# Optimization experiments

Hardware: AMD Instinct MI355X
Metric: run time of the kernel (lower is better)

The kernel has to match this reference:

```python
import jax, jax.numpy as jnp
from jax import lax

D_MODEL = 1024
BATCH = 16
SEQ = 4096
DEPTH = 2

N_EVEN = (DEPTH + 1) // 2
N_ODD = DEPTH // 2
D_FF = 4 * D_MODEL
NORM_EPS = 1e-6
CHUNK = 128

RWKV_WIDTH = D_MODEL // 2
RWKV_HEAD_DIM = 64
RWKV_HEADS = RWKV_WIDTH // RWKV_HEAD_DIM
DECAY_LORA = 64
ICL_LORA = 64
GATE_LORA = 128
RWKV_GN_EPS = 64e-5
RWKV_COLS = 3 * RWKV_WIDTH + DECAY_LORA + ICL_LORA + GATE_LORA

RET_WIDTH = D_MODEL - RWKV_WIDTH
RET_HEADS = 4
RET_HEAD_DIM = RET_WIDTH // RET_HEADS
ROPE_BASE = 10000.0
RET_COLS = 4 * RET_WIDTH
AB_COLS = RWKV_COLS + RET_COLS

MLSTM_HEADS = 8
MLSTM_QK_DIM = D_MODEL // 2 // MLSTM_HEADS
MLSTM_V_DIM = D_MODEL // MLSTM_HEADS
MLSTM_CONV = 4
GATE_SOFTCAP = 15.0
MLSTM_QK_COLS = 2 * MLSTM_HEADS * MLSTM_QK_DIM
C_COLS = MLSTM_QK_COLS + 2 * D_MODEL + 2 * MLSTM_HEADS


F32 = jnp.float32


def rms_norm(x, g):
    xf = x.astype(F32)
    y = xf * lax.rsqrt(jnp.mean(xf * xf, axis=-1, keepdims=True) + NORM_EPS)
    return (y * g.astype(F32)).astype(x.dtype)


def token_shift(x):
    return jnp.pad(x, ((0, 0), (1, 0), (0, 0)))[:, :-1]


def split_heads(x, n_heads):
    return x.reshape(x.shape[:-1] + (n_heads, x.shape[-1] // n_heads))


def rwkv7_scan(r, decay, k, v, a, b):
    bsz, _, n_heads, n = r.shape
    xs = tuple(jnp.moveaxis(t, 1, 0) for t in (r, decay, k, v, a, b))

    def step(state, inp):
        r_t, w_t, k_t, v_t, a_t, b_t = inp
        sa = jnp.einsum('bhij,bhj->bhi', state, a_t)
        state = (state * w_t[:, :, None, :] + sa[..., None] * b_t[:, :, None, :]
                 + v_t[..., None] * k_t[:, :, None, :])
        return state, jnp.einsum('bhij,bhj->bhi', state, r_t)

    s0 = jnp.zeros((bsz, n_heads, n, n), F32)
    _, y = lax.scan(step, s0, xs)
    return jnp.moveaxis(y, 0, 1)


def rwkv7_group(p, mu, w0, w_up, a0, a_up, g_up, k_k, k_a, r_k, ln_w, ln_b):
    bsz, seq, _ = p.shape
    p = p + (token_shift(p) - p) * mu
    cuts = [RWKV_WIDTH, 2 * RWKV_WIDTH, 3 * RWKV_WIDTH,
            3 * RWKV_WIDTH + DECAY_LORA, 3 * RWKV_WIDTH + DECAY_LORA + ICL_LORA]
    r, k, v, w_lo, a_lo, g_lo = jnp.split(p, cuts, axis=-1)
    w = -jax.nn.softplus(-(w0 + jnp.tanh(w_lo) @ w_up)) - 0.5
    decay = jnp.exp(-jnp.exp(w.astype(F32)))
    a = jax.nn.sigmoid(a0 + a_lo @ a_up)
    g = jax.nn.sigmoid(g_lo) @ g_up
    kk = split_heads((k * k_k).astype(F32), RWKV_HEADS)
    kk = kk * lax.rsqrt(jnp.maximum(jnp.sum(kk * kk, -1, keepdims=True), 1e-24))
    k = k * (1.0 + (a - 1.0) * k_a)
    rh, kh, vh, ah = [split_heads(t.astype(F32), RWKV_HEADS) for t in (r, k, v, a)]
    dh = split_heads(decay, RWKV_HEADS)
    y = rwkv7_scan(rh, dh, kh, vh, -kk, kk * ah)
    mean = jnp.mean(y, -1, keepdims=True)
    var = jnp.mean(jnp.square(y - mean), -1, keepdims=True)
    y = (y - mean) * lax.rsqrt(var + RWKV_GN_EPS)
    y = y.reshape(bsz, seq, RWKV_WIDTH) * ln_w + ln_b
    bonus = jnp.sum(rh * kh * r_k, -1, keepdims=True) * vh
    y = (y + bonus.reshape(bsz, seq, RWKV_WIDTH)) * g
    return y.astype(p.dtype)


def rotary(x, pos):
    d = x.shape[-1]
    inv = ROPE_BASE ** (-jnp.arange(0, d, 2, dtype=F32) / d)
    ang = pos[:, None] * inv[None, :]
    cos = jnp.cos(ang)[None, :, None, :]
    sin = jnp.sin(ang)[None, :, None, :]
    x1, x2 = x[..., : d // 2], x[..., d // 2:]
    return jnp.concatenate([x1 * cos - x2 * sin, x1 * sin + x2 * cos], axis=-1)


def chunk_bthd(x):
    bsz, seq, h, d = x.shape
    return x.reshape(bsz, seq // CHUNK, CHUNK, h, d).transpose(1, 0, 3, 2, 4)


def unchunk_bthd(x):
    nc, bsz, h, l, d = x.shape
    return x.transpose(1, 0, 3, 2, 4).reshape(bsz, nc * l, h, d)


def retention_chunkwise(q, k, v):
    bsz, _, n_heads, d = q.shape
    log_gamma = jnp.log1p(-jnp.exp2(-5.0 - jnp.arange(n_heads, dtype=F32)))
    idx = jnp.arange(CHUNK, dtype=F32)
    rel = idx[:, None] - idx[None, :]
    causal = rel >= 0
    decay_mat = jnp.where(causal[None], jnp.exp(log_gamma[:, None, None] * jnp.where(causal, rel, 0.0)[None]), 0.0)
    q_decay = jnp.exp(log_gamma[:, None] * (idx + 1.0)[None])
    k_decay = jnp.exp(log_gamma[:, None] * (CHUNK - 1.0 - idx)[None])
    chunk_decay = jnp.exp(log_gamma * CHUNK)

    def step(state, inp):
        qc, kc, vc = inp
        s = jnp.einsum('bhld,bhmd->bhlm', qc, kc) * decay_mat
        o = (jnp.einsum('bhlm,bhme->bhle', s, vc)
             + jnp.einsum('bhld,bhde->bhle', qc, state) * q_decay[None, :, :, None])
        state = (state * chunk_decay[None, :, None, None]
                 + jnp.einsum('bhmd,bhme->bhde', kc * k_decay[None, :, :, None], vc))
        return state, o

    s0 = jnp.zeros((bsz, n_heads, d, d), F32)
    _, o = lax.scan(step, s0, (chunk_bthd(q), chunk_bthd(k), chunk_bthd(v)))
    return unchunk_bthd(o)


def retention_group(p, pos):
    bsz, seq, _ = p.shape
    q, k, v, g = jnp.split(p, 4, axis=-1)
    q = rotary(split_heads(q.astype(F32), RET_HEADS), pos)
    k = rotary(split_heads(k.astype(F32), RET_HEADS), pos) * (RET_HEAD_DIM ** -0.5)
    v = split_heads(v.astype(F32), RET_HEADS)
    o = retention_chunkwise(q, k, v)
    o = o * lax.rsqrt(jnp.mean(o * o, -1, keepdims=True) + NORM_EPS)
    y = o.reshape(bsz, seq, RET_WIDTH) * jax.nn.silu(g.astype(F32))
    return y.astype(p.dtype)


def causal_depthwise_conv(x, w, b):
    n_taps = w.shape[0]
    seq = x.shape[1]
    xp = jnp.pad(x, ((0, 0), (n_taps - 1, 0), (0, 0)))
    return sum(xp[:, j:j + seq] * w[j] for j in range(n_taps)) + b


def to_chunks(x):
    bsz, h, seq = x.shape[:3]
    x = x.reshape((bsz, h, seq // CHUNK, CHUNK) + x.shape[3:])
    return jnp.moveaxis(x, 2, 0)


def from_chunks(x):
    x = jnp.moveaxis(x, 0, 2)
    return x.reshape(x.shape[:2] + (x.shape[2] * x.shape[3],) + x.shape[4:])


def mlstm_chunkwise(q, k, v, log_i, log_f):
    bsz, n_heads, _, dk = q.shape
    dv = v.shape[-1]
    causal = jnp.tril(jnp.ones((CHUNK, CHUNK), bool))

    def step(carry, inp):
        c_st, n_st, m_st = carry
        qc, kc, vc, li, lf = inp
        b = jnp.cumsum(lf, axis=-1)
        log_d = jnp.where(causal, b[..., :, None] - b[..., None, :] + li[..., None, :], -jnp.inf)
        log_inter = b + m_st[..., None]
        m_t = jnp.maximum(jnp.max(log_d, axis=-1), log_inter)
        s = jnp.einsum('bhld,bhsd->bhls', qc, kc) * jnp.exp(log_d - m_t[..., None])
        inter = jnp.exp(log_inter - m_t)
        num = (jnp.einsum('bhls,bhse->bhle', s, vc)
               + inter[..., None] * jnp.einsum('bhld,bhde->bhle', qc, c_st))
        den = jnp.sum(s, axis=-1) + inter * jnp.einsum('bhld,bhd->bhl', qc, n_st)
        h = num / jnp.maximum(jnp.abs(den), jnp.exp(-m_t))[..., None]
        b_end = b[..., -1]
        log_w = b_end[..., None] - b + li
        m_new = jnp.maximum(b_end + m_st, jnp.max(log_w, axis=-1))
        kw = kc * jnp.exp(log_w - m_new[..., None])[..., None]
        carry_scale = jnp.exp(b_end + m_st - m_new)
        c_st = carry_scale[..., None, None] * c_st + jnp.einsum('bhsd,bhse->bhde', kw, vc)
        n_st = carry_scale[..., None] * n_st + jnp.sum(kw, axis=2)
        return (c_st, n_st, m_new), h

    carry0 = (jnp.zeros((bsz, n_heads, dk, dv), F32),
              jnp.zeros((bsz, n_heads, dk), F32),
              jnp.zeros((bsz, n_heads), F32))
    xs = (to_chunks(q), to_chunks(k), to_chunks(v), to_chunks(log_i), to_chunks(log_f))
    _, h = lax.scan(step, carry0, xs)
    return from_chunks(h)


def softcap(x):
    return GATE_SOFTCAP * jnp.tanh(x / GATE_SOFTCAP)


def mlstm_group(p, conv_w, conv_b, i_bias, f_bias, norm_w):
    bsz, seq, _ = p.shape
    cuts = [MLSTM_QK_COLS, MLSTM_QK_COLS + D_MODEL, MLSTM_QK_COLS + 2 * D_MODEL,
            MLSTM_QK_COLS + 2 * D_MODEL + MLSTM_HEADS]
    qk, v, o, i_pre, f_pre = jnp.split(p, cuts, axis=-1)
    qk = jax.nn.silu(causal_depthwise_conv(qk, conv_w, conv_b))
    q, k = jnp.split(qk.astype(F32), 2, axis=-1)
    q = split_heads(q, MLSTM_HEADS).transpose(0, 2, 1, 3)
    k = split_heads(k, MLSTM_HEADS).transpose(0, 2, 1, 3) * (MLSTM_QK_DIM ** -0.5)
    vh = split_heads(v.astype(F32), MLSTM_HEADS).transpose(0, 2, 1, 3)
    log_i = softcap((i_pre + i_bias).astype(F32)).transpose(0, 2, 1)
    log_f = jax.nn.log_sigmoid(softcap((f_pre + f_bias).astype(F32))).transpose(0, 2, 1)
    h = mlstm_chunkwise(q, k, vh, log_i, log_f).transpose(0, 2, 1, 3)
    h = h * lax.rsqrt(jnp.mean(h * h, -1, keepdims=True) + NORM_EPS)
    h = h * norm_w.astype(F32).reshape(MLSTM_HEADS, MLSTM_V_DIM)
    y = h.reshape(bsz, seq, D_MODEL) * jax.nn.sigmoid(o.astype(F32))
    return y.astype(p.dtype)


def squared_relu_mlp(h, w1, w2):
    return jnp.square(jax.nn.relu(h @ w1)) @ w2


def setup_inputs(seed: int = 0) -> dict:
    key = jax.random.key(seed)
    ks = jax.random.split(key, 32)
    nrm = jax.random.normal
    uni = jax.random.uniform
    E, O, D = N_EVEN, N_ODD, D_MODEL
    return {
        'x': nrm(ks[0], (BATCH, SEQ, D), F32),
        'norm_mix_g': 1.0 + 0.02 * nrm(ks[1], (DEPTH, D), F32),
        'norm_mlp_g': 1.0 + 0.02 * nrm(ks[2], (DEPTH, D), F32),
        'norm_final_g': 1.0 + 0.02 * nrm(ks[3], (D,), F32),
        'ab_w_in': nrm(ks[4], (E, D, AB_COLS), F32) * D ** -0.5,
        'rwkv_mu': uni(ks[5], (E, RWKV_COLS), F32),
        'rwkv_w0': uni(ks[6], (E, RWKV_WIDTH), F32, minval=-6.5, maxval=-1.5),
        'rwkv_w_up': nrm(ks[7], (E, DECAY_LORA, RWKV_WIDTH), F32) * 0.1 * DECAY_LORA ** -0.5,
        'rwkv_a0': 0.1 * nrm(ks[8], (E, RWKV_WIDTH), F32),
        'rwkv_a_up': nrm(ks[9], (E, ICL_LORA, RWKV_WIDTH), F32) * ICL_LORA ** -0.5,
        'rwkv_g_up': nrm(ks[10], (E, GATE_LORA, RWKV_WIDTH), F32) * GATE_LORA ** -0.5,
        'rwkv_k_k': 0.85 + 0.05 * nrm(ks[11], (E, RWKV_WIDTH), F32),
        'rwkv_k_a': 1.0 + 0.05 * nrm(ks[12], (E, RWKV_WIDTH), F32),
        'rwkv_r_k': 0.1 * nrm(ks[13], (E, RWKV_HEADS, RWKV_HEAD_DIM), F32),
        'rwkv_ln_w': 1.0 + 0.02 * nrm(ks[14], (E, RWKV_WIDTH), F32),
        'rwkv_ln_b': 0.02 * nrm(ks[15], (E, RWKV_WIDTH), F32),
        'ab_w_out': nrm(ks[16], (E, D, D), F32) * D ** -0.5,
        'c_w_in': nrm(ks[17], (O, D, C_COLS), F32) * D ** -0.5,
        'c_conv_w': nrm(ks[18], (O, MLSTM_CONV, MLSTM_QK_COLS), F32) * MLSTM_CONV ** -0.5,
# ... rest of the reference not shown
```

## Files before the change

### kernel.hip

```cpp
#include <hip/hip_runtime.h>
#include <hip/hip_cooperative_groups.h>
#include <cstdint>
#include <cstdio>
namespace cg = cooperative_groups;

typedef unsigned short bf16_t;
typedef short bf16x8 __attribute__((ext_vector_type(8)));
typedef float f32x4 __attribute__((ext_vector_type(4)));
typedef unsigned u32x4 __attribute__((ext_vector_type(4)));
typedef unsigned u32x2 __attribute__((ext_vector_type(2)));

constexpr int MTOK = 65536, SEQ = 4096;
constexpr size_t MB = 1024 * 1024;
constexpr size_t WS_WT_AB = 0;
constexpr size_t WS_WT_ABO = WS_WT_AB + 3840 * 1024 * 2;
constexpr size_t WS_WT_W1_0 = WS_WT_ABO + 1024 * 1024 * 2;
constexpr size_t WS_WT_W2_0 = WS_WT_W1_0 + 4096 * 1024 * 2;
constexpr size_t WS_WT_C = WS_WT_W2_0 + 4096 * 1024 * 2;
constexpr size_t WS_WT_CO = WS_WT_C + 3328 * 1024 * 2;
constexpr size_t WS_WT_W1_1 = WS_WT_CO + 1024 * 1024 * 2;
constexpr size_t WS_WT_W2_1 = WS_WT_W1_1 + 4096 * 1024 * 2;
constexpr size_t WS_WT_LORA = WS_WT_W2_1 + 4096 * 1024 * 2;
constexpr size_t WS_COS = WS_WT_LORA + 1536 * 256 * 2;
constexpr size_t WS_SIN = WS_COS + 4096 * 64 * 4;
// ... 15 lines not shown

struct Params {
    const float* x; const float* norm_mix_g; const float* norm_mlp_g; const float* norm_final_g;
    const float* ab_w_in; const float* rwkv_mu; const float* rwkv_w0; const float* rwkv_w_up; const float* rwkv_a0; const float* rwkv_a_up;
    const float* rwkv_g_up; const float* rwkv_k_k; const float* rwkv_k_a; const float* rwkv_r_k; const float* rwkv_ln_w; const float* rwkv_ln_b;
    const float* ab_w_out; const float* c_w_in; const float* c_conv_w; const float* c_conv_b; const float* c_i_bias; const float* c_f_bias;
    const float* c_norm_w; const float* c_w_out; const float* mlp_w1; const float* mlp_w2;
    float* out; unsigned char* ws;
};

typedef const Params __attribute__((address_space(4)))* KP;
__device__ __forceinline__ KP launder(KP p) { asm volatile("" : "+s"(p)); return p; }
__device__ __forceinline__ int launder_tid(const int wvs) { int l; asm volatile("v_mbcnt_lo_u32_b32 %0, -1, 0\n\tv_mbcnt_hi_u32_b32 %0, -1, %0" : "=v"(l)); return wvs * 64 + l; }
extern __shared__ __attribute__((aligned(16))) unsigned char smem[];

__device__ __forceinline__ unsigned pk2(float lo, float hi) { unsigned r; asm("v_cvt_pk_bf16_f32 %0, %1, %2" : "=v"(r) : "v"(lo), "v"(hi)); return r; }
__device__ __forceinline__ u32x4 pk8(const f32x4 a, const f32x4 b) { u32x4 w; w.x = pk2(a[0], a[1]); w.y = pk2(a[2], a[3]); w.z = pk2(b[0], b[1]); w.w = pk2(b[2], b[3]); return w; }
__device__ __forceinline__ bf16_t f2bf(float f) { return (bf16_t)(pk2(f, 0.f) & 0xffffu); }
__device__ __forceinline__ float bflo(unsigned u) { return __uint_as_float(u << 16); }
__device__ __forceinline__ float bfhi(unsigned u) { return __uint_as_float(u & 0xffff0000u); }
__device__ __forceinline__ float sigmoidf_(float z) { return 1.f / (1.f + __expf(-z)); }
__device__ __forceinline__ float sigmoid_fast(float z) { return __builtin_amdgcn_rcpf(1.f + __expf(-z)); }
template <int CTRL> __device__ __forceinline__ float dpp_add(float v) {
    return v + __builtin_bit_cast(float, __builtin_amdgcn_update_dpp(0, __builtin_bit_cast(int, v), CTRL, 0xf, 0xf, false));
}
__device__ __forceinline__ float red8(float v) { v = dpp_add<0xB1>(v); v = dpp_add<0x4E>(v); v = dpp_add<0x141>(v); return v; }
__device__ __forceinline__ float red16(float v) { v += __shfl_xor(v, 1); v += __shfl_xor(v, 2); v += __shfl_xor(v, 4); v += __shfl_xor(v, 8); return v; }
__device__ __forceinline__ float wave_sum(float v) { v = red16(v); v += __shfl_xor(v, 16); v += __shfl_xor(v, 32); return v; }

constexpr int BM = 256, BK = 64, HALF = 128, HT = HALF * BK, GEMM_LDS = 8 * HT * 2;
__device__ __forceinline__ int lds_byte(int r, int c) { int st = (r >> 4) * 2 + (c >> 5), rr = r & 15, cc = c & 31, ob = rr * 64 + cc * 2; return st * 1024 + (ob ^ (((ob >> 9) & 1) << 5)); }
__device__ __forceinline__ void stage_rc(int b, int& R, int& C) { int st = b / 1024, sb = b % 1024, swz = sb ^ (((sb >> 9) & 1) << 5); R = (st >> 1) * 16 + swz / 64; C = (st & 1) * 32 + (swz % 64) / 2; }

template <int N, int K, class Epi, bool PADSKIP = false>
__device__ __forceinline__ void gemm_phase(const bf16_t* __restrict__ A, const bf16_t* __restrict__ Bt, const Epi epi, const int wvs) {
    typedef __attribute__((address_space(3))) unsigned char lds_u8;
    typedef __attribute__((address_space(3))) unsigned lds_u32;
    typedef __attribute__((address_space(3))) bf16x8 lds_bf16x8;
    lds_u8* lds = (lds_u8*)smem;
    constexpr int HTB = HALF * BK * 2;
    constexpr int nN = N / BM, ntiles = (MTOK / BM) * nN, nt = K / BK;
    const int tid = launder_tid(wvs), wid = wvs, lane = tid & 63, wr = wid >> 2, wc = wid & 3, fr = lane & 15, fq = lane >> 4;
    unsigned voff[2], voffB[2];
#pragma unroll
    for (int i = 0; i < 2; ++i) { int R, C; stage_rc(tid * 16 + i * 8192, R, C); voff[i] = (unsigned)(R * K + C) * 2u;
        const int rho = R & 31, Rb = Epi::PERM ? ((R & ~31) + 8 * ((rho & 15) >> 2) + 4 * (rho >> 4) + (rho & 3)) : R; voffB[i] = (unsigned)(Rb * K + C) * 2u; }
    constexpr size_t kstep = (size_t)(BK * 2), hstep = (size_t)HALF * K * 2, tstep = 2 * hstep;
    const unsigned ldsw = (unsigned)wid * 1024u;
    const int aoff = lds_byte(wr * 64 + fr, fq * 8), boff = lds_byte(wc * 32 + fr, fq * 8);
#define PG8_SA(b, h) (((b) * 2 + (h)) * HTB)
#define PG8_SB(b, h) ((4 + (b) * 2 + (h)) * HTB)
#define PG8_STAGE(bufoff, gbase) PG8_STAGEV(bufoff, gbase, voff)
#define PG8_STAGEV(bufoff, gbase, vo_) do { _Pragma("unroll") for (int _i = 0; _i < 2; ++_i) \
        __builtin_amdgcn_global_load_lds((const unsigned*)((const char*)(gbase) + vo_[_i]), (lds_u32*)(lds + (bufoff) + ldsw + _i * 8192), 16, 0, 0); } while (0)
#define PG8_LDA(dst, b, h) do { _Pragma("unroll") for (int m = 0; m < 4; ++m) _Pragma("unroll") for (int k = 0; k < 2; ++k) dst[m][k] = *(const lds_bf16x8*)(lds + PG8_SA(b, h) + aoff + m * 2048 + k * 1024); } while (0)
#define PG8_LDB(dst, b, h) do { _Pragma("unroll") for (int n = 0; n < 2; ++n) _Pragma("unroll") for (int k = 0; k < 2; ++k) dst[n][k] = *(const lds_bf16x8*)(lds + PG8_SB(b, h) + boff + n * 2048 + k * 1024); } while (0)
#define PG8_MMA(ai, bj, At, Bt_) do { __builtin_amdgcn_s_setprio(1); _Pragma("unroll") for (int m = 0; m < 4; ++m) _Pragma("unroll") for (int n = 0; n < 2; ++n) _Pragma("unroll") for (int k = 0; k < 2; ++k) \
        acc[ai][bj][m][n] = __builtin_amdgcn_mfma_f32_16x16x32_bf16(Bt_[n][k], At[m][k], acc[ai][bj][m][n], 0, 0, 0); __builtin_amdgcn_s_setprio(0); } while (0)
#define PG8_WAIT_V(n) asm volatile("s_waitcnt vmcnt(" #n ")" ::: "memory")
#define PG8_WAIT_L(n) asm volatile("s_waitcnt lgkmcnt(" #n ")" ::: "memory")
#define PG8_BAR __builtin_amdgcn_s_barrier()
#define PG8_SCHED __builtin_amdgcn_sched_barrier(0)
#define PG8_TILE(t_, pm_, pn_) do { const int w_ = ((t_) & 7) * (ntiles / 8) + ((t_) >> 3); const int g_ = w_ / (8 * nN), r_ = w_ - g_ * (8 * nN); pm_ = g_ * 8 + (r_ & 7); pn_ = r_ >> 3; } while (0)
    int tile = blockIdx.x;
    if (tile >= ntiles) return;
    int cpm, cpn; PG8_TILE(tile, cpm, cpn);
    f32x4 acc[2][2][4][2];
#pragma unroll
    for (int a_ = 0; a_ < 2; ++a_)
#pragma unroll
        for (int b_ = 0; b_ < 2; ++b_)
#pragma unroll
            for (int m = 0; m < 4; ++m)
#pragma unroll
                for (int n = 0; n < 2; ++n) acc[a_][b_][m][n] = (f32x4){0.f, 0.f, 0.f, 0.f};
    bf16x8 At[4][2], B0[2][2], B1[2][2];
    const char* cA = (const char*)A + (size_t)cpm * tstep; const char* cB = (const char*)Bt + (size_t)cpn * tstep;
    PG8_STAGEV(PG8_SB(0, 0), cB, voffB); PG8_STAGEV(PG8_SB(0, 1), cB + hstep, voffB); PG8_STAGE(PG8_SA(0, 0), cA); PG8_STAGE(PG8_SA(0, 1), cA + hstep);
    if (wr == 1) PG8_BAR;
    PG8_WAIT_V(2); PG8_BAR;
    PG8_STAGEV(PG8_SB(1, 0), cB + kstep, voffB); PG8_STAGE(PG8_SA(1, 0), cA + kstep); PG8_STAGEV(PG8_SB(1, 1), cB + hstep + kstep, voffB);
    PG8_WAIT_V(6); PG8_BAR;
    for (;;) {
        const int ntile = tile + gridDim.x; const bool has_next = ntile < ntiles;
        int npm = cpm, npn = cpn; if (has_next) PG8_TILE(ntile, npm, npn);
        const char* nA = (const char*)A + (size_t)npm * tstep; const char* nB = (const char*)Bt + (size_t)npn * tstep;
        for (int t = 0; t < nt; t += 2) {
            const bool last = (t == nt - 2);
            const char* a1 = cA + (size_t)(t + 1) * kstep;
            const char* a2 = last ? nA : cA + (size_t)(t + 2) * kstep; const char* b2 = last ? nB : cB + (size_t)(t + 2) * kstep;
            const char* a3 = a2 + kstep; const char* b3 = b2 + kstep;
            PG8_LDB(B0, 0, 0); PG8_LDB(B1, 0, 1); PG8_SCHED; PG8_LDA(At, 0, 0); PG8_STAGE(PG8_SA(1, 1), a1 + hstep);
            PG8_WAIT_V(8); PG8_WAIT_L(0); PG8_BAR; PG8_MMA(0, 0, At, B0); if (!(PADSKIP && cpn == nN - 1)) PG8_MMA(0, 1, At, B1); PG8_BAR; PG8_SCHED;
            PG8_LDA(At, 0, 1); PG8_STAGEV(PG8_SB(0, 0), b2, voffB); PG8_STAGEV(PG8_SB(0, 1), b2 + hstep, voffB); PG8_STAGE(PG8_SA(0, 0), a2);
            PG8_WAIT_V(8); PG8_WAIT_L(0); PG8_BAR; PG8_MMA(1, 0, At, B0); if (!(PADSKIP && cpn == nN - 1)) PG8_MMA(1, 1, At, B1); PG8_BAR; PG8_SCHED;
            PG8_LDB(B0, 1, 0); PG8_LDB(B1, 1, 1); PG8_SCHED; PG8_LDA(At, 1, 0); PG8_STAGE(PG8_SA(0, 1), a2 + hstep);
            PG8_WAIT_V(8); PG8_WAIT_L(0); PG8_BAR; PG8_MMA(0, 0, At, B0); if (!(PADSKIP && cpn == nN - 1)) PG8_MMA(0, 1, At, B1); PG8_BAR; PG8_SCHED;
            PG8_LDA(At, 1, 1); PG8_STAGEV(PG8_SB(1, 0), b3, voffB); PG8_STAGEV(PG8_SB(1, 1), b3 + hstep, voffB); PG8_STAGE(PG8_SA(1, 0), a3);
            PG8_WAIT_V(8); PG8_WAIT_L(0); PG8_BAR; PG8_MMA(1, 0, At, B0); if (!(PADSKIP && cpn == nN - 1)) PG8_MMA(1, 1, At, B1); PG8_BAR; PG8_SCHED;
        }
        if (wr == 0) PG8_BAR;
        {
            const int tid_e = launder_tid(wvs), wr_e = (tid_e >> 8) & 1, wc_e = (tid_e >> 6) & 3, fr_e = tid_e & 15, fq_e = (tid_e >> 4) & 3;
            const int brow = cpm * BM, bcol = cpn * BM; float rowss = 0.f; (void)rowss;
            volatile __attribute__((address_space(3))) float* rsL = (volatile __attribute__((address_space(3))) float*)(lds + GEMM_LDS + 64);
            if constexpr (Epi::ROWSCALE) {
                if (tid_e < 256) rsL[tid_e] = epi.rowscale(brow + tid_e);
                PG8_WAIT_L(0); PG8_BAR; asm volatile("" ::: "memory");
            }
#pragma unroll
            for (int ai = 0; ai < 2; ++ai)
#pragma unroll
                for (int m = 0; m < 4; ++m)
#pragma unroll
                    for (int bj = 0; bj < 2; ++bj) {
                        if constexpr (Epi::ROWSCALE) epi.op8s(brow + ai * HALF + wr_e * 64 + m * 16 + fr_e, bcol + bj * HALF + wc_e * 32 + fq_e * 8, acc[ai][bj][m][0], acc[ai][bj][m][1], rsL[ai * HALF + wr_e * 64 + m * 16 + fr_e]);
                        else if constexpr (Epi::ROWSS) { const float ss_ = epi.op8r(brow + ai * HALF + wr_e * 64 + m * 16 + fr_e, bcol + bj * HALF + wc_e * 32 + fq_e * 8, acc[ai][bj][m][0], acc[ai][bj][m][1]);
                            if (bj == 0) rowss = ss_; else epi.rowdone(brow + ai * HALF + wr_e * 64 + m * 16 + fr_e, rowss + ss_, fq_e); }
                        else if constexpr (Epi::PERM) epi.op8(brow + ai * HALF + wr_e * 64 + m * 16 + fr_e, bcol + bj * HALF + wc_e * 32 + fq_e * 8, acc[ai][bj][m][0], acc[ai][bj][m][1]);
                        else {
#pragma unroll
                            for (int n = 0; n < 2; ++n)
                                epi(brow + ai * HALF + wr_e * 64 + m * 16 + fr_e, bcol + bj * HALF + wc_e * 32 + n * 16 + fq_e * 4, acc[ai][bj][m][n]);
                        }
                    }
        }
        if (!has_next) break;
#pragma unroll
        for (int a_ = 0; a_ < 2; ++a_)
#pragma unroll
            for (int b_ = 0; b_ < 2; ++b_)
#pragma unroll
                for (int m = 0; m < 4; ++m)
#pragma unroll
                    for (int n = 0; n < 2; ++n) acc[a_][b_][m][n] = (f32x4){0.f, 0.f, 0.f, 0.f};
        tile = ntile; cpm = npm; cpn = npn; cA = nA; cB = nB;
        if (wr == 1) PG8_BAR;
    }
    PG8_WAIT_V(0);
    PG8_BAR;
#undef PG8_SA
#undef PG8_SB
#undef PG8_STAGE
#undef PG8_STAGEV
#undef PG8_LDA
#undef PG8_LDB
#undef PG8_MMA
#undef PG8_WAIT_V
#undef PG8_WAIT_L
#undef PG8_BAR
#undef PG8_SCHED
#undef PG8_TILE
}

struct EpiP0 { static constexpr bool PERM = true; static constexpr bool ROWSCALE = false; static constexpr bool ROWSS = false; bf16_t* prw; bf16_t* pret;
    __device__ __forceinline__ void op8(int row, int col, f32x4 v0, f32x4 v1) const {
        const u32x4 w = pk8(v0, v1);
        if (col < 1792) *(u32x4*)(prw + (size_t)row * 1792 + col) = w; else *(u32x4*)(pret + (size_t)row * 2048 + (col - 1792)) = w; } };
struct EpiLora { static constexpr bool PERM = true; static constexpr bool ROWSCALE = false; static constexpr bool ROWSS = false; bf16_t* base;
    __device__ __forceinline__ void op8(int row, int col, f32x4 v0, f32x4 v1) const {
        *(u32x4*)(base + (size_t)(col >> 9) * ((size_t)MTOK * 512) + (size_t)row * 512 + (col & 511)) = pk8(v0, v1); } };
__device__ __forceinline__ float sumsq8(const f32x4 a, const f32x4 b) { return ((a[0] * a[0] + a[1] * a[1]) + (a[2] * a[2] + a[3] * a[3])) + ((b[0] * b[0] + b[1] * b[1]) + (b[2] * b[2] + b[3] * b[3])); }
struct EpiResidIn { static constexpr bool PERM = true; static constexpr bool ROWSCALE = false; static constexpr bool ROWSS = true; const float* xin; bf16_t* xout; unsigned long long* r2;
    __device__ __forceinline__ float op8r(int row, int col, f32x4 v0, f32x4 v1) const {
        const float* xi = xin + (size_t)row * 1024 + col;
        const f32x4 x0 = *(const f32x4*)xi + v0, x1 = *(const f32x4*)(xi + 4) + v1; *(u32x4*)(xout + (size_t)row * 1024 + col) = pk8(x0, x1);
        return sumsq8(x0, x1); }
    __device__ __forceinline__ void rowdone(int row, float ss, int fq) const { ss += __shfl_xor(ss, 16); ss += __shfl_xor(ss, 32); if (fq == 0) atomicAdd(r2 + row, (unsigned long long)(ss * 1048576.0f + 0.5f)); } };
struct EpiResidN { static constexpr bool PERM = true; static constexpr bool ROWSCALE = false; static constexpr bool ROWSS = true; bf16_t* x; unsigned long long* r2;
    __device__ __forceinline__ float op8r(int row, int col, f32x4 v0, f32x4 v1) const {
        bf16_t* xp = x + (size_t)row * 1024 + col; const u32x4 r = *(const u32x4*)xp;
        f32x4 r0, r1; r0[0] = bflo(r[0]); r0[1] = bfhi(r[0]); r0[2] = bflo(r[1]); r0[3] = bfhi(r[1]); r1[0] = bflo(r[2]); r1[1] = bfhi(r[2]); r1[2] = bflo(r[3]); r1[3] = bfhi(r[3]);
        const f32x4 x0 = r0 + v0, x1 = r1 + v1; *(u32x4*)xp = pk8(x0, x1);
        return sumsq8(x0, x1); }
    __device__ __forceinline__ void rowdone(int row, float ss, int fq) const { ss += __shfl_xor(ss, 16); ss += __shfl_xor(ss, 32); if (fq == 0) atomicAdd(r2 + row, (unsigned long long)(ss * 1048576.0f + 0.5f)); } };
struct EpiResid { static constexpr bool PERM = true; static constexpr bool ROWSCALE = false; static constexpr bool ROWSS = false; bf16_t* x;
    __device__ __forceinline__ void op8(int row, int col, f32x4 v0, f32x4 v1) const {
        bf16_t* xp = x + (size_t)row * 1024 + col; const u32x4 r = *(const u32x4*)xp;
        f32x4 r0, r1; r0[0] = bflo(r[0]); r0[1] = bfhi(r[0]); r0[2] = bflo(r[1]); r0[3] = bfhi(r[1]); r1[0] = bflo(r[2]); r1[1] = bfhi(r[2]); r1[2] = bflo(r[3]); r1[3] = bfhi(r[3]);
        *(u32x4*)xp = pk8(r0 + v0, r1 + v1); } };
struct EpiRelu2 { static constexpr bool PERM = true; static constexpr bool ROWSS = false; static constexpr bool ROWSCALE = true; bf16_t* hid; const unsigned long long* r2;
    __device__ __forceinline__ float rowscale(int row) const { return __builtin_amdgcn_rcpf((float)r2[row] * (1.0f / (1024.0f * 1048576.0f)) + 1e-6f); }
    __device__ __forceinline__ void op8s(int row, int col, f32x4 v0, f32x4 v1, float rs2) const {
        f32x4 t0, t1; for (int i = 0; i < 4; ++i) { const float r0 = fmaxf(v0[i], 0.f), r1 = fmaxf(v1[i], 0.f); t0[i] = r0 * r0 * rs2; t1[i] = r1 * r1 * rs2; }
        *(u32x4*)(hid + (size_t)row * 4096 + col) = pk8(t0, t1); } };
struct EpiC { static constexpr bool PERM = true; static constexpr bool ROWSS = false; static constexpr bool ROWSCALE = true; bf16_t* pc; float* gates; const unsigned long long* r2;
    __device__ __forceinline__ float rowscale(int row) const { return rsqrtf((float)r2[row] * (1.0f / (1024.0f * 1048576.0f)) + 1e-6f); }
    __device__ __forceinline__ void op8s(int row, int col, f32x4 v0, f32x4 v1, float rs) const {
        v0 = v0 * rs; v1 = v1 * rs;
        if (col < 3072) *(u32x4*)(pc + (size_t)row * 3072 + col) = pk8(v0, v1);
        else if (col < 3088) { float* gp = gates + (size_t)row * 16 + (col - 3072); *(f32x4*)gp = v0; *(f32x4*)(gp + 4) = v1; } } };

__device__ __forceinline__ void transpose_job(const float* __restrict__ src, bf16_t* __restrict__ dst, const int K, const int N, const int Npad, const int wvs, const int bid, const int nb, const float* __restrict__ gk = nullptr) {
    float* tile = (float*)smem;
    const int nkt = K / 64, nnt = Npad / 64, tid = launder_tid(wvs);
    for (int t = bid; t < nkt * nnt; t += nb) {
        const int kt = t % nkt, ntl = t / nkt, k0 = kt * 64, n0 = ntl * 64;
        const int r = tid >> 4, c4 = (tid & 15) * 4;
#pragma unroll
        for (int p = 0; p < 2; ++p) { const int k = r + p * 32; f32x4 v = {0.f, 0.f, 0.f, 0.f};
            if (n0 + c4 < N) v = *(const f32x4*)(src + (size_t)(k0 + k) * N + n0 + c4);
            if (gk) v = v * gk[k0 + k];
            tile[k * 65 + c4 + 0] = v[0]; tile[k * 65 + c4 + 1] = v[1]; tile[k * 65 + c4 + 2] = v[2]; tile[k * 65 + c4 + 3] = v[3]; }
        __syncthreads();
        const int n = tid >> 3, k8 = (tid & 7) * 8;
        const float* s = tile + k8 * 65 + n;
        u32x4 o; o.x = pk2(s[0], s[65]); o.y = pk2(s[2 * 65], s[3 * 65]); o.z = pk2(s[4 * 65], s[5 * 65]); o.w = pk2(s[6 * 65], s[7 * 65]);
        *(u32x4*)(dst + (size_t)(n0 + n) * K + k0 + k8) = o;
        __syncthreads();
    }
}

__device__ __forceinline__ void norm_phase(const float* __restrict__ X, const float* __restrict__ g, bf16_t* __restrict__ Hout, float* __restrict__ Fout, const int wvs) {
    const int tid = launder_tid(wvs);
    const int wid = tid >> 6, lane = tid & 63;
    f32x4 gv[4];
#pragma unroll
    for (int j = 0; j < 4; ++j) gv[j] = *(const f32x4*)(g + lane * 4 + j * 256);
    for (int row = blockIdx.x * 8 + wid; row < MTOK; row += gridDim.x * 8) {
        const float* xr = X + (size_t)row * 1024 + lane * 4;
        f32x4 v[4]; float s = 0.f;
#pragma unroll
        for (int j = 0; j < 4; ++j) { v[j] = *(const f32x4*)(xr + j * 256); s += (v[j][0] * v[j][0] + v[j][1] * v[j][1]) + (v[j][2] * v[j][2] + v[j][3] * v[j][3]); }
// ... 121 lines not shown
                SC_LOAD(Y, t + 1);
                SC_STEP(X, t);
                if (t + 2 < TC) SC_LOAD(X, t + 2);
                SC_STEP(Y, t + 1);
            }
            lds_barrier();
        }
        lds_barrier();
#undef SC_LOAD
#undef SC_STEP
    } else {
        const bf16_t* prw = (const bf16_t*)(p->ws + WS_D_PRW);
        const bf16_t* Wb = (const bf16_t*)(p->ws + WS_D_W);
        const bf16_t* AGb = (const bf16_t*)(p->ws + WS_D_AG);
        const bf16_t* Gb = (const bf16_t*)(p->ws + WS_D_G);
        bf16_t* YC = (bf16_t*)(p->ws + WS_H);
        const int ptid = tid - 256, st = ptid >> 4, sc = (ptid & 15) * 4, ch = h * 64 + sc;
        const f32x4 mu_r = *(const f32x4*)(p->rwkv_mu + ch), mu_k = *(const f32x4*)(p->rwkv_mu + 512 + ch), mu_v = *(const f32x4*)(p->rwkv_mu + 1024 + ch);
        const f32x4 kkc = *(const f32x4*)(p->rwkv_k_k + ch), kac = *(const f32x4*)(p->rwkv_k_a + ch), rkc = *(const f32x4*)(p->rwkv_r_k + ch);
        const f32x4 lnw = *(const f32x4*)(p->rwkv_ln_w + ch), lnb = *(const f32x4*)(p->rwkv_ln_b + ch);
        const f32x4 w0c = *(const f32x4*)(p->rwkv_w0 + ch), a0c = *(const f32x4*)(p->rwkv_a0 + ch);
        u32x2 r_c, r_p, k_c, k_p, v_c, v_p, w_r, ag_r, g_r;
#define RW_LOAD(c) do { const int t_ = (c) * TC + st; const size_t row_ = (size_t)b * SEQ + t_; const bf16_t* pr_ = prw + row_ * 1792 + ch; \
        r_c = *(const u32x2*)(pr_); k_c = *(const u32x2*)(pr_ + 512); v_c = *(const u32x2*)(pr_ + 1024); \
        if (t_ > 0) { r_p = *(const u32x2*)(pr_ - 1792); k_p = *(const u32x2*)(pr_ - 1792 + 512); v_p = *(const u32x2*)(pr_ - 1792 + 1024); } \
        else { r_p = (u32x2){0u, 0u}; k_p = r_p; v_p = r_p; } \
        w_r = *(const u32x2*)(Wb + row_ * 512 + ch); ag_r = *(const u32x2*)(AGb + row_ * 512 + ch); } while (0)
#define RW_WRITE(buf) do { float* d_ = (buf) + st * 384 + sc; \
        f32x4 rr_, kk_, vv_, ag_, ew_; \
        for (int e = 0; e < 2; ++e) { \
            { const float c0 = bflo(r_c[e]), c1 = bfhi(r_c[e]), p0 = bflo(r_p[e]), p1 = bfhi(r_p[e]); rr_[2 * e] = c0 + (p0 - c0) * mu_r[2 * e]; rr_[2 * e + 1] = c1 + (p1 - c1) * mu_r[2 * e + 1]; } \
            { const float c0 = bflo(k_c[e]), c1 = bfhi(k_c[e]), p0 = bflo(k_p[e]), p1 = bfhi(k_p[e]); kk_[2 * e] = c0 + (p0 - c0) * mu_k[2 * e]; kk_[2 * e + 1] = c1 + (p1 - c1) * mu_k[2 * e + 1]; } \
            { const float c0 = bflo(v_c[e]), c1 = bfhi(v_c[e]), p0 = bflo(v_p[e]), p1 = bfhi(v_p[e]); vv_[2 * e] = c0 + (p0 - c0) * mu_v[2 * e]; vv_[2 * e + 1] = c1 + (p1 - c1) * mu_v[2 * e + 1]; } \
            ag_[2 * e] = sigmoidf_(bflo(ag_r[e]) + a0c[2 * e]); ag_[2 * e + 1] = sigmoidf_(bfhi(ag_r[e]) + a0c[2 * e + 1]); \
            ew_[2 * e] = 0.60653066f * sigmoidf_(bflo(w_r[e]) + w0c[2 * e]); ew_[2 * e + 1] = 0.60653066f * sigmoidf_(bfhi(w_r[e]) + w0c[2 * e + 1]); } \
        const f32x4 kn_ = kk_ * kkc; float ss_ = (kn_[0] * kn_[0] + kn_[1] * kn_[1]) + (kn_[2] * kn_[2] + kn_[3] * kn_[3]); ss_ = red16(ss_); \
        const float rn_ = rsqrtf(fmaxf(ss_, 1e-24f)); const f32x4 kkn_ = kn_ * rn_; \
        f32x4 dec_; for (int e = 0; e < 4; ++e) dec_[e] = __expf(-ew_[e]); \
        *(f32x4*)(d_) = -kkn_; *(f32x4*)(d_ + 64) = dec_; *(f32x4*)(d_ + 128) = kkn_ * ag_; \
        *(f32x4*)(d_ + 192) = kk_ * (1.0f + (ag_ - 1.0f) * kac); *(f32x4*)(d_ + 256) = rr_; *(f32x4*)(d_ + 320) = vv_; } while (0)
#define RW_POST(c) do { const float* buf_ = bufs + ((c) & 1) * (TC * 384); const float* yp_ = yl + ((c) & 1) * (TC * 512) + st * 512 + sc * 8; \
            f32x4 y4; \
            for (int e = 0; e < 4; ++e) { const f32x4 q0 = *(const f32x4*)(yp_ + e * 8), q1 = *(const f32x4*)(yp_ + e * 8 + 4); y4[e] = ((q0[0] + q0[1]) + (q0[2] + q0[3])) + ((q1[0] + q1[1]) + (q1[2] + q1[3])); } \
            float s = (y4[0] + y4[1]) + (y4[2] + y4[3]); s = red16(s); \
            const float mean = s * (1.0f / 64.0f); const f32x4 d = y4 - mean; \
            float q = (d[0] * d[0] + d[1] * d[1]) + (d[2] * d[2] + d[3] * d[3]); q = red16(q); \
            const float rstd = rsqrtf(q * (1.0f / 64.0f) + 64e-5f); \
            const f32x4 rr = *(const f32x4*)(buf_ + st * 384 + 256 + sc), km = *(const f32x4*)(buf_ + st * 384 + 192 + sc), vv = *(const f32x4*)(buf_ + st * 384 + 320 + sc); \
            const f32x4 bt = rr * km * rkc; float bonus = (bt[0] + bt[1]) + (bt[2] + bt[3]); bonus = red16(bonus); \
            f32x4 gg; gg[0] = bflo(g_r[0]); gg[1] = bfhi(g_r[0]); gg[2] = bflo(g_r[1]); gg[3] = bfhi(g_r[1]); \
            const f32x4 o = ((d * rstd) * lnw + lnb + bonus * vv) * gg; \
            u32x2 w; w.x = pk2(o[0], o[1]); w.y = pk2(o[2], o[3]); \
            const size_t row_ = (size_t)b * SEQ + (c) * TC + st; \
            *(u32x2*)(YC + row_ * 1024 + ch) = w; } while (0)
#define RW_GLOAD(c) do { const size_t row_ = (size_t)b * SEQ + (c) * TC + st; g_r = *(const u32x2*)(Gb + row_ * 512 + ch); } while (0)
        RW_LOAD(0);
        RW_WRITE(bufs);
        RW_LOAD(1);
        lds_barrier();
        for (int c = 0; c < NC; ++c) {
            if (c >= 1) { RW_POST(c - 1); }
            RW_GLOAD(c);
            if (c + 1 < NC) RW_WRITE(bufs + ((c + 1) & 1) * (TC * 384));
            if (c + 2 < NC) RW_LOAD(c + 2);
            lds_barrier();
        }
        RW_POST(NC - 1);
        lds_barrier();
// ... 339 lines not shown
        const unsigned gen = old / nloc;
        if (old + 1u == (gen + 1u) * nloc) {
            __builtin_amdgcn_fence(__ATOMIC_RELEASE, "agent");
            asm volatile("s_waitcnt vmcnt(0)" ::: "memory");
            const unsigned og = xb_add(&bar[XB_TOP], 1u);
            const unsigned tg = og / nx;
            if (og + 1u == (tg + 1u) * nx) xb_add(&bar[XB_TOPGEN], 1u);
            else XB_SPIN(xb_ld(&bar[XB_TOPGEN]) == tg, bar);
            __builtin_amdgcn_fence(__ATOMIC_ACQUIRE, "agent");
            xb_add(&bar[XB_XGEN(b.x)], 1u);
            asm volatile("s_waitcnt vmcnt(0)" ::: "memory");
        } else {
            XB_SPIN(xb_ld(&bar[XB_XGEN(b.x)]) == gen, bar);
            __builtin_amdgcn_fence(__ATOMIC_ACQUIRE, "agent");
            asm volatile("s_waitcnt vmcnt(0)" ::: "memory");
        }
    }
    __syncthreads();
}

__global__ void __launch_bounds__(512) fwd_megakernel(const Params p_unused) {
    cg::grid_group grid = cg::this_grid();
    const KP kp0 = (KP)__builtin_amdgcn_kernarg_segment_ptr();
    const int wvs = __builtin_amdgcn_readfirstlane((int)(threadIdx.x >> 6));
    XcdBarrier xbar; xbar.bar = (unsigned*)(launder(kp0)->ws + WS_BAR); xbar.x = xb_xcc_id(); xbar.st = (volatile lds_uword*)(smem + GEMM_LDS);
    if (launder_tid(wvs) == 0) { xbar.st[0] = 0u; xbar.st[1] = 0u; (void)xb_add(&xbar.bar[XB_XCNT(xbar.x)], 1u); }
#define WSP (launder(kp0)->ws)
    prologue_phase(launder(kp0), wvs);
    grid.sync();
    { unsigned char* ws = WSP; gemm_phase<3840, 1024>((const bf16_t*)(ws + WS_H), (const bf16_t*)(ws + WS_WT_AB), EpiP0{(bf16_t*)(ws + WS_D_PRW), (bf16_t*)(ws + WS_C)}, wvs); }
    xcd_barrier(xbar, wvs);
    lora_in_phase(launder(kp0), wvs);
    xcd_barrier(xbar, wvs);
    { KP p = launder(kp0); unsigned char* ws = p->ws; gemm_phase<1536, 256>((const bf16_t*)(ws + WS_D_L), (const bf16_t*)(ws + WS_WT_LORA),
               EpiLora{(bf16_t*)(ws + WS_D_W)}, wvs); }
    xcd_barrier(xbar, wvs);
    if (blockIdx.x < 128) rwkv_scan_unit(launder(kp0), blockIdx.x, wvs);
    else if (blockIdx.x < 192) retention_unit(launder(kp0), blockIdx.x - 128, wvs);
    else if (blockIdx.x < 256) late_weights(launder(kp0), wvs, blockIdx.x - 192, 64);
    xcd_barrier(xbar, wvs);
    { KP p = launder(kp0); unsigned char* ws = p->ws; gemm_phase<1024, 1024>((const bf16_t*)(ws + WS_H), (const bf16_t*)(ws + WS_WT_ABO), EpiResidIn{p->x, (bf16_t*)(ws + WS_C), (unsigned long long*)(ws + WS_R2)}, wvs); }
    xcd_barrier(xbar, wvs);
    { unsigned char* ws = WSP; gemm_phase<4096, 1024>((const bf16_t*)(ws + WS_C), (const bf16_t*)(ws + WS_WT_W1_0), EpiRelu2{(bf16_t*)(ws + WS_D), (const unsigned long long*)(ws + WS_R2)}, wvs); }
    xcd_barrier(xbar, wvs);
    { unsigned char* ws = WSP; gemm_phase<1024, 4096>((const bf16_t*)(ws + WS_D), (const bf16_t*)(ws + WS_WT_W2_0), EpiResidN{(bf16_t*)(ws + WS_C), (unsigned long long*)(ws + WS_R2) + MTOK}, wvs); }
    xcd_barrier(xbar, wvs);
    { unsigned char* ws = WSP; gemm_phase<3328, 1024, EpiC, true>((const bf16_t*)(ws + WS_C), (const bf16_t*)(ws + WS_WT_C), EpiC{(bf16_t*)(ws + WS_D), (float*)(ws + WS_GATES), (const unsigned long long*)(ws + WS_R2) + MTOK}, wvs); }
    xcd_barrier(xbar, wvs);
    if (blockIdx.x < 256) mlstm_unit(launder(kp0), blockIdx.x, wvs);
    xcd_barrier(xbar, wvs);
    { unsigned char* ws = WSP; gemm_phase<1024, 1024>((const bf16_t*)(ws + WS_H), (const bf16_t*)(ws + WS_WT_CO), EpiResidN{(bf16_t*)(ws + WS_C), (unsigned long long*)(ws + WS_R2) + 2 * MTOK}, wvs); }
    xcd_barrier(xbar, wvs);
    { unsigned char* ws = WSP; gemm_phase<4096, 1024>((const bf16_t*)(ws + WS_C), (const bf16_t*)(ws + WS_WT_W1_1), EpiRelu2{(bf16_t*)(ws + WS_D), (const unsigned long long*)(ws + WS_R2) + 2 * MTOK}, wvs); }
    xcd_barrier(xbar, wvs);
    { unsigned char* ws = WSP; gemm_phase<1024, 4096>((const bf16_t*)(ws + WS_D), (const bf16_t*)(ws + WS_WT_W2_1), EpiResid{(bf16_t*)(ws + WS_C)}, wvs); }
    xcd_barrier(xbar, wvs);
    { KP p = launder(kp0); unsigned char* ws = p->ws; norm_phase_b((const bf16_t*)(ws + WS_C), p->norm_final_g, nullptr, p->out, wvs); }
#undef WSP
}

extern "C" void kernel_launch(void* const* d_in, const int* in_sizes, int n_in, void* d_out, int out_size, void* d_ws, size_t ws_size, hipStream_t stream) {
    constexpr int LDS_BYTES = GEMM_LDS + 64 + 1024;
    static int grid_blocks = 0;
    if (!grid_blocks) {
        int dev = 0, cus = 0, per_cu = 0;
        hipGetDevice(&dev);
        hipDeviceGetAttribute(&cus, hipDeviceAttributeMultiprocessorCount, dev);
        hipFuncSetAttribute((const void*)fwd_megakernel, hipFuncAttributeMaxDynamicSharedMemorySize, LDS_BYTES);
        hipOccupancyMaxActiveBlocksPerMultiprocessor(&per_cu, (const void*)fwd_megakernel, 512, LDS_BYTES);
        if (per_cu < 1) per_cu = 1;
        grid_blocks = cus;
        if (grid_blocks != 256) fprintf(stderr, "kernel_launch: expected 256 CUs, got %d\n", grid_blocks);
    }
    (void)hipMemsetAsync((unsigned char*)d_ws + WS_BAR, 0, WS_BAR_BYTES, stream);
    Params hp{};
    const float** pp = (const float**)&hp;
    for (int i = 0; i < 26; ++i) pp[i] = (const float*)d_in[i];
    hp.out = (float*)d_out; hp.ws = (unsigned char*)d_ws;
    void* args[] = {&hp};
    hipError_t e = hipLaunchCooperativeKernel((const void*)fwd_megakernel, dim3(grid_blocks), dim3(512), args, LDS_BYTES, stream);
// ... 3 lines not shown
```

Baseline: 4.652 ms.

## Halve LoRA GEMM K via block-diagonal K select; nontemporal stores; fast sigmoid

```diff
diff --git a/kernel.hip b/kernel.hip
--- a/kernel.hip
+++ b/kernel.hip
@@ -71,7 +71,7 @@
 __device__ __forceinline__ int lds_byte(int r, int c) { int st = (r >> 4) * 2 + (c >> 5), rr = r & 15, cc = c & 31, ob = rr * 64 + cc * 2; return st * 1024 + (ob ^ (((ob >> 9) & 1) << 5)); }
 __device__ __forceinline__ void stage_rc(int b, int& R, int& C) { int st = b / 1024, sb = b % 1024, swz = sb ^ (((sb >> 9) & 1) << 5); R = (st >> 1) * 16 + swz / 64; C = (st & 1) * 32 + (swz % 64) / 2; }
 
-template <int N, int K, class Epi, bool PADSKIP = false>
+template <int N, int K, class Epi, int LD = K, bool KSEL = false>
 __device__ __forceinline__ void gemm_phase(const bf16_t* __restrict__ A, const bf16_t* __restrict__ Bt, const Epi epi, const int wvs) {
     typedef __attribute__((address_space(3))) unsigned char lds_u8;
     typedef __attribute__((address_space(3))) unsigned lds_u32;
@@ -82,9 +82,9 @@
     const int tid = launder_tid(wvs), wid = wvs, lane = tid & 63, wr = wid >> 2, wc = wid & 3, fr = lane & 15, fq = lane >> 4;
     unsigned voff[2], voffB[2];
 #pragma unroll
-    for (int i = 0; i < 2; ++i) { int R, C; stage_rc(tid * 16 + i * 8192, R, C); voff[i] = (unsigned)(R * K + C) * 2u;
-        const int rho = R & 31, Rb = Epi::PERM ? ((R & ~31) + 8 * ((rho & 15) >> 2) + 4 * (rho >> 4) + (rho & 3)) : R; voffB[i] = (unsigned)(Rb * K + C) * 2u; }
-    constexpr size_t kstep = (size_t)(BK * 2), hstep = (size_t)HALF * K * 2, tstep = 2 * hstep;
+    for (int i = 0; i < 2; ++i) { int R, C; stage_rc(tid * 16 + i * 8192, R, C); voff[i] = (unsigned)(R * LD + C) * 2u;
+        const int rho = R & 31, Rb = Epi::PERM ? ((R & ~31) + 8 * ((rho & 15) >> 2) + 4 * (rho >> 4) + (rho & 3)) : R; voffB[i] = (unsigned)(Rb * LD + C) * 2u; }
+    constexpr size_t kstep = (size_t)(BK * 2), hstep = (size_t)HALF * LD * 2, tstep = 2 * hstep;
     const unsigned ldsw = (unsigned)wid * 1024u;
     const int aoff = lds_byte(wr * 64 + fr, fq * 8), boff = lds_byte(wc * 32 + fr, fq * 8);
 #define PG8_SA(b, h) (((b) * 2 + (h)) * HTB)
@@ -114,7 +114,7 @@
 #pragma unroll
                 for (int n = 0; n < 2; ++n) acc[a_][b_][m][n] = (f32x4){0.f, 0.f, 0.f, 0.f};
     bf16x8 At[4][2], B0[2][2], B1[2][2];
-    const char* cA = (const char*)A + (size_t)cpm * tstep; const char* cB = (const char*)Bt + (size_t)cpn * tstep;
+    const char* cA = (const char*)A + (size_t)cpm * tstep + (KSEL && cpn >= 4 ? 256 : 0); const char* cB = (const char*)Bt + (size_t)cpn * tstep + (KSEL && cpn >= 4 ? 256 : 0);
     PG8_STAGEV(PG8_SB(0, 0), cB, voffB); PG8_STAGEV(PG8_SB(0, 1), cB + hstep, voffB); PG8_STAGE(PG8_SA(0, 0), cA); PG8_STAGE(PG8_SA(0, 1), cA + hstep);
     if (wr == 1) PG8_BAR;
     PG8_WAIT_V(2); PG8_BAR;
@@ -123,20 +123,20 @@
     for (;;) {
         const int ntile = tile + gridDim.x; const bool has_next = ntile < ntiles;
         int npm = cpm, npn = cpn; if (has_next) PG8_TILE(ntile, npm, npn);
-        const char* nA = (const char*)A + (size_t)npm * tstep; const char* nB = (const char*)Bt + (size_t)npn * tstep;
+        const char* nA = (const char*)A + (size_t)npm * tstep + (KSEL && npn >= 4 ? 256 : 0); const char* nB = (const char*)Bt + (size_t)npn * tstep + (KSEL && npn >= 4 ? 256 : 0);
         for (int t = 0; t < nt; t += 2) {
             const bool last = (t == nt - 2);
             const char* a1 = cA + (size_t)(t + 1) * kstep;
             const char* a2 = last ? nA : cA + (size_t)(t + 2) * kstep; const char* b2 = last ? nB : cB + (size_t)(t + 2) * kstep;
             const char* a3 = a2 + kstep; const char* b3 = b2 + kstep;
             PG8_LDB(B0, 0, 0); PG8_LDB(B1, 0, 1); PG8_SCHED; PG8_LDA(At, 0, 0); PG8_STAGE(PG8_SA(1, 1), a1 + hstep);
-            PG8_WAIT_V(8); PG8_WAIT_L(0); PG8_BAR; PG8_MMA(0, 0, At, B0); if (!(PADSKIP && cpn == nN - 1)) PG8_MMA(0, 1, At, B1); PG8_BAR; PG8_SCHED;
+            PG8_WAIT_V(8); PG8_WAIT_L(0); PG8_BAR; PG8_MMA(0, 0, At, B0); PG8_MMA(0, 1, At, B1); PG8_BAR; PG8_SCHED;
             PG8_LDA(At, 0, 1); PG8_STAGEV(PG8_SB(0, 0), b2, voffB); PG8_STAGEV(PG8_SB(0, 1), b2 + hstep, voffB); PG8_STAGE(PG8_SA(0, 0), a2);
-            PG8_WAIT_V(8); PG8_WAIT_L(0); PG8_BAR; PG8_MMA(1, 0, At, B0); if (!(PADSKIP && cpn == nN - 1)) PG8_MMA(1, 1, At, B1); PG8_BAR; PG8_SCHED;
+            PG8_WAIT_V(8); PG8_WAIT_L(0); PG8_BAR; PG8_MMA(1, 0, At, B0); PG8_MMA(1, 1, At, B1); PG8_BAR; PG8_SCHED;
             PG8_LDB(B0, 1, 0); PG8_LDB(B1, 1, 1); PG8_SCHED; PG8_LDA(At, 1, 0); PG8_STAGE(PG8_SA(0, 1), a2 + hstep);
-            PG8_WAIT_V(8); PG8_WAIT_L(0); PG8_BAR; PG8_MMA(0, 0, At, B0); if (!(PADSKIP && cpn == nN - 1)) PG8_MMA(0, 1, At, B1); PG8_BAR; PG8_SCHED;
+            PG8_WAIT_V(8); PG8_WAIT_L(0); PG8_BAR; PG8_MMA(0, 0, At, B0); PG8_MMA(0, 1, At, B1); PG8_BAR; PG8_SCHED;
             PG8_LDA(At, 1, 1); PG8_STAGEV(PG8_SB(1, 0), b3, voffB); PG8_STAGEV(PG8_SB(1, 1), b3 + hstep, voffB); PG8_STAGE(PG8_SA(1, 0), a3);
-            PG8_WAIT_V(8); PG8_WAIT_L(0); PG8_BAR; PG8_MMA(1, 0, At, B0); if (!(PADSKIP && cpn == nN - 1)) PG8_MMA(1, 1, At, B1); PG8_BAR; PG8_SCHED;
+            PG8_WAIT_V(8); PG8_WAIT_L(0); PG8_BAR; PG8_MMA(1, 0, At, B0); PG8_MMA(1, 1, At, B1); PG8_BAR; PG8_SCHED;
         }
         if (wr == 0) PG8_BAR;
         {
@@ -195,7 +195,7 @@
 struct EpiP0 { static constexpr bool PERM = true; static constexpr bool ROWSCALE = false; static constexpr bool ROWSS = false; bf16_t* prw; bf16_t* pret;
     __device__ __forceinline__ void op8(int row, int col, f32x4 v0, f32x4 v1) const {
         const u32x4 w = pk8(v0, v1);
-        if (col < 1792) *(u32x4*)(prw + (size_t)row * 1792 + col) = w; else *(u32x4*)(pret + (size_t)row * 2048 + (col - 1792)) = w; } };
+        if (col < 1792) __builtin_nontemporal_store(w, (u32x4*)(prw + (size_t)row * 1792 + col)); else __builtin_nontemporal_store(w, (u32x4*)(pret + (size_t)row * 2048 + (col - 1792))); } };
 struct EpiLora { static constexpr bool PERM = true; static constexpr bool ROWSCALE = false; static constexpr bool ROWSS = false; bf16_t* base;
     __device__ __forceinline__ void op8(int row, int col, f32x4 v0, f32x4 v1) const {
         *(u32x4*)(base + (size_t)(col >> 9) * ((size_t)MTOK * 512) + (size_t)row * 512 + (col & 511)) = pk8(v0, v1); } };
@@ -222,12 +222,12 @@
     __device__ __forceinline__ float rowscale(int row) const { return __builtin_amdgcn_rcpf((float)r2[row] * (1.0f / (1024.0f * 1048576.0f)) + 1e-6f); }
     __device__ __forceinline__ void op8s(int row, int col, f32x4 v0, f32x4 v1, float rs2) const {
         f32x4 t0, t1; for (int i = 0; i < 4; ++i) { const float r0 = fmaxf(v0[i], 0.f), r1 = fmaxf(v1[i], 0.f); t0[i] = r0 * r0 * rs2; t1[i] = r1 * r1 * rs2; }
-        *(u32x4*)(hid + (size_t)row * 4096 + col) = pk8(t0, t1); } };
+        __builtin_nontemporal_store(pk8(t0, t1), (u32x4*)(hid + (size_t)row * 4096 + col)); } };
 struct EpiC { static constexpr bool PERM = true; static constexpr bool ROWSS = false; static constexpr bool ROWSCALE = true; bf16_t* pc; float* gates; const unsigned long long* r2;
     __device__ __forceinline__ float rowscale(int row) const { return rsqrtf((float)r2[row] * (1.0f / (1024.0f * 1048576.0f)) + 1e-6f); }
     __device__ __forceinline__ void op8s(int row, int col, f32x4 v0, f32x4 v1, float rs) const {
         v0 = v0 * rs; v1 = v1 * rs;
-        if (col < 3072) *(u32x4*)(pc + (size_t)row * 3072 + col) = pk8(v0, v1);
+        if (col < 3072) __builtin_nontemporal_store(pk8(v0, v1), (u32x4*)(pc + (size_t)row * 3072 + col));
         else if (col < 3088) { float* gp = gates + (size_t)row * 16 + (col - 3072); *(f32x4*)gp = v0; *(f32x4*)(gp + 4) = v1; } } };
 
 __device__ __forceinline__ void transpose_job(const float* __restrict__ src, bf16_t* __restrict__ dst, const int K, const int N, const int Npad, const int wvs, const int bid, const int nb, const float* __restrict__ gk = nullptr) {
@@ -415,8 +415,8 @@
             { const float c0 = bflo(r_c[e]), c1 = bfhi(r_c[e]), p0 = bflo(r_p[e]), p1 = bfhi(r_p[e]); rr_[2 * e] = c0 + (p0 - c0) * mu_r[2 * e]; rr_[2 * e + 1] = c1 + (p1 - c1) * mu_r[2 * e + 1]; } \
             { const float c0 = bflo(k_c[e]), c1 = bfhi(k_c[e]), p0 = bflo(k_p[e]), p1 = bfhi(k_p[e]); kk_[2 * e] = c0 + (p0 - c0) * mu_k[2 * e]; kk_[2 * e + 1] = c1 + (p1 - c1) * mu_k[2 * e + 1]; } \
             { const float c0 = bflo(v_c[e]), c1 = bfhi(v_c[e]), p0 = bflo(v_p[e]), p1 = bfhi(v_p[e]); vv_[2 * e] = c0 + (p0 - c0) * mu_v[2 * e]; vv_[2 * e + 1] = c1 + (p1 - c1) * mu_v[2 * e + 1]; } \
-            ag_[2 * e] = sigmoidf_(bflo(ag_r[e]) + a0c[2 * e]); ag_[2 * e + 1] = sigmoidf_(bfhi(ag_r[e]) + a0c[2 * e + 1]); \
-            ew_[2 * e] = 0.60653066f * sigmoidf_(bflo(w_r[e]) + w0c[2 * e]); ew_[2 * e + 1] = 0.60653066f * sigmoidf_(bfhi(w_r[e]) + w0c[2 * e + 1]); } \
+            ag_[2 * e] = sigmoid_fast(bflo(ag_r[e]) + a0c[2 * e]); ag_[2 * e + 1] = sigmoid_fast(bfhi(ag_r[e]) + a0c[2 * e + 1]); \
+            ew_[2 * e] = 0.60653066f * sigmoid_fast(bflo(w_r[e]) + w0c[2 * e]); ew_[2 * e + 1] = 0.60653066f * sigmoid_fast(bfhi(w_r[e]) + w0c[2 * e + 1]); } \
         const f32x4 kn_ = kk_ * kkc; float ss_ = (kn_[0] * kn_[0] + kn_[1] * kn_[1]) + (kn_[2] * kn_[2] + kn_[3] * kn_[3]); ss_ = red16(ss_); \
         const float rn_ = rsqrtf(fmaxf(ss_, 1e-24f)); const f32x4 kkn_ = kn_ * rn_; \
         f32x4 dec_; for (int e = 0; e < 4; ++e) dec_[e] = __expf(-ew_[e]); \
@@ -822,7 +822,7 @@
     xcd_barrier(xbar, wvs);
     lora_in_phase(launder(kp0), wvs);
     xcd_barrier(xbar, wvs);
-    { KP p = launder(kp0); unsigned char* ws = p->ws; gemm_phase<1536, 256>((const bf16_t*)(ws + WS_D_L), (const bf16_t*)(ws + WS_WT_LORA),
+    { KP p = launder(kp0); unsigned char* ws = p->ws; gemm_phase<1536, 128, EpiLora, 256, true>((const bf16_t*)(ws + WS_D_L), (const bf16_t*)(ws + WS_WT_LORA),
                EpiLora{(bf16_t*)(ws + WS_D_W)}, wvs); }
     xcd_barrier(xbar, wvs);
     if (blockIdx.x < 128) rwkv_scan_unit(launder(kp0), blockIdx.x, wvs);
@@ -835,7 +835,7 @@
     xcd_barrier(xbar, wvs);
     { unsigned char* ws = WSP; gemm_phase<1024, 4096>((const bf16_t*)(ws + WS_D), (const bf16_t*)(ws + WS_WT_W2_0), EpiResidN{(bf16_t*)(ws + WS_C), (unsigned long long*)(ws + WS_R2) + MTOK}, wvs); }
     xcd_barrier(xbar, wvs);
-    { unsigned char* ws = WSP; gemm_phase<3328, 1024, EpiC, true>((const bf16_t*)(ws + WS_C), (const bf16_t*)(ws + WS_WT_C), EpiC{(bf16_t*)(ws + WS_D), (float*)(ws + WS_GATES), (const unsigned long long*)(ws + WS_R2) + MTOK}, wvs); }
+    { unsigned char* ws = WSP; gemm_phase<3328, 1024>((const bf16_t*)(ws + WS_C), (const bf16_t*)(ws + WS_WT_C), EpiC{(bf16_t*)(ws + WS_D), (float*)(ws + WS_GATES), (const unsigned long long*)(ws + WS_R2) + MTOK}, wvs); }
     xcd_barrier(xbar, wvs);
     if (blockIdx.x < 256) mlstm_unit(launder(kp0), blockIdx.x, wvs);
     xcd_barrier(xbar, wvs);
```

Result: no change. 4.594 ms (-1.2%).
